# Kernel tuning notes

Hardware: AMD Instinct MI355X
Metric: run time of the kernel (lower is better)

Reference implementation:

```python
"""One layer of a hybrid diffusion / flow-matching backbone over latent tokens, with an un-noised context prefix.

Each layer has two sub-layers that share the residual stream.
  1. A token-mixer sub-layer with parallel head groups (Hymba style). One combined input projection
     feeds two mixers: 12 grouped-query attention heads and 4 Fourier channel groups. Their outputs
     are concatenated and sent through one output projection.
  2. A squared-ReLU MLP.
Both sub-layers use pre-RMSNorm, adaLN shift/scale/gate and plain residual adds. A final RMSNorm is applied.

Inputs:
  x     (BATCH, SEQ, D_MODEL)      noisy latent tokens (flattened grid, GRID_W columns)
  c     (BATCH, D_MODEL)           conditioning vector
  ctx   (BATCH, CTX_LEN, D_MODEL)  context token sequence
  c_ctx (D_MODEL,)                 learned constant conditioning vector for context tokens
  per-layer weights stacked over DEPTH
Output:
  (BATCH, SEQ, D_MODEL) latent stream after the final RMSNorm.
"""
import jax, jax.numpy as jnp
from jax import lax

D_MODEL = 2048
BATCH = 4
SEQ = 2048
DEPTH = 1

GRID_W = 64
CTX_LEN = 256
HEAD_DIM = 128
N_Q_HEADS = 12
N_KV_HEADS = 4
Q_PER_KV = N_Q_HEADS // N_KV_HEADS
N_FOURIER_GROUPS = 4
FOURIER_GROUP_DIM = 128
ATTN_WIDTH = N_Q_HEADS * HEAD_DIM
KV_WIDTH = N_KV_HEADS * HEAD_DIM
FOURIER_WIDTH = N_FOURIER_GROUPS * FOURIER_GROUP_DIM
IN_WIDTH = ATTN_WIDTH + 2 * KV_WIDTH + FOURIER_WIDTH
MIX_WIDTH = ATTN_WIDTH + FOURIER_WIDTH
D_FF = 4 * D_MODEL
Q_BLOCK = 128
ROPE_THETA = 10000.0
ROPE_AXIS_DIM = HEAD_DIM // 2
N_MOD = 6
EPS = 1e-6


def rmsnorm(x, g):
    xf = x.astype(jnp.float32)
    y = xf * lax.rsqrt(jnp.mean(xf * xf, axis=-1, keepdims=True) + EPS)
    return (y * g.astype(jnp.float32)).astype(x.dtype)


def modulate(h, shift, scale):
    return h * (1.0 + scale) + shift


def axial_rope_tables(rows):
    t = jnp.arange(rows * GRID_W)
    row = (t // GRID_W).astype(jnp.float32)
    col = (t % GRID_W).astype(jnp.float32)
    inv = ROPE_THETA ** (-jnp.arange(0, ROPE_AXIS_DIM, 2, dtype=jnp.float32) / ROPE_AXIS_DIM)
    ang_r = row[:, None, None] * inv
    ang_c = col[:, None, None] * inv
    return (jnp.cos(ang_r), jnp.sin(ang_r), jnp.cos(ang_c), jnp.sin(ang_c))


def rotate(x, cos, sin):
    half = x.shape[-1] // 2
    x1, x2 = x[..., :half], x[..., half:]
    return jnp.concatenate([x1 * cos - x2 * sin, x2 * cos + x1 * sin], axis=-1)


def apply_axial_rope(x, tabs):
    cr, sr, cc, sc = tabs
    xf = x.astype(jnp.float32)
    y = jnp.concatenate([rotate(xf[..., :ROPE_AXIS_DIM], cr, sr),
                         rotate(xf[..., ROPE_AXIS_DIM:], cc, sc)], axis=-1)
    return y.astype(x.dtype)


def heads(t, n):
    return t.reshape(t.shape[:-1] + (n, HEAD_DIM))


def gqa_scores_out(qblk, k_f, v_f):
    s = jnp.einsum('bqkgd,bnkd->bkgqn', qblk.astype(jnp.float32), k_f) * (HEAD_DIM ** -0.5)
    p = jax.nn.softmax(s, axis=-1)
    return jnp.einsum('bkgqn,bnkd->bqkgd', p, v_f)


def latent_attention(q, k, v, kc, vc):
    B, S = q.shape[0], q.shape[1]
    nblk = S // Q_BLOCK
    k_f = jnp.concatenate([kc, k], axis=1).astype(jnp.float32)
    v_f = jnp.concatenate([vc, v], axis=1).astype(jnp.float32)
    qb = q.reshape(B, nblk, Q_BLOCK, N_KV_HEADS, Q_PER_KV, HEAD_DIM)
    qb = jnp.moveaxis(qb, 1, 0)
    out = lax.map(lambda qblk: gqa_scores_out(qblk, k_f, v_f), qb)
    out = jnp.moveaxis(out, 0, 1).reshape(B, S, ATTN_WIDTH)
    return out.astype(q.dtype)


def context_attention(qc, kc, vc):
    B, L = qc.shape[0], qc.shape[1]
    qb = qc.reshape(B, L, N_KV_HEADS, Q_PER_KV, HEAD_DIM)
    o = gqa_scores_out(qb, kc.astype(jnp.float32), vc.astype(jnp.float32))
    return o.reshape(B, L, ATTN_WIDTH).astype(qc.dtype)


def fourier_mix(u, w_f):
    B, N = u.shape[0], u.shape[1]
    ug = u.reshape(B, N, N_FOURIER_GROUPS, FOURIER_GROUP_DIM).astype(jnp.float32)
    f = jnp.fft.fft2(ug, axes=(1, 3), norm='ortho').real
    y = jnp.einsum('bngc,gcd->bngd', f, w_f.astype(jnp.float32))
    return y.reshape(B, N, FOURIER_WIDTH).astype(u.dtype)


def split_proj(p):
    q = p[..., :ATTN_WIDTH]
    k = p[..., ATTN_WIDTH:ATTN_WIDTH + KV_WIDTH]
    v = p[..., ATTN_WIDTH + KV_WIDTH:ATTN_WIDTH + 2 * KV_WIDTH]
    u = p[..., ATTN_WIDTH + 2 * KV_WIDTH:]
    return q, k, v, u


def sq_relu_mlp(h, w1, w2):
    a = jax.nn.relu(h @ w1)
    return (a * a) @ w2


def hybrid_layer(x, ctx, mod_lat, mod_ctx, g1, w_in, q_g, k_g, w_f, w_out, g2, w1, w2, tabs, update_ctx):
    sh1, sc1, gt1, sh2, sc2, gt2 = jnp.split(mod_lat, N_MOD, axis=-1)
    csh1, csc1, cgt1, csh2, csc2, cgt2 = jnp.split(mod_ctx, N_MOD, axis=-1)

    hc = modulate(rmsnorm(ctx, g1), csh1, csc1)
    if update_ctx:
        qc, kc, vc, uc = split_proj(hc @ w_in)
    else:
        kv = hc @ w_in[:, ATTN_WIDTH:ATTN_WIDTH + 2 * KV_WIDTH]
        kc, vc = kv[..., :KV_WIDTH], kv[..., KV_WIDTH:]
    kc = rmsnorm(heads(kc, N_KV_HEADS), k_g)
    vc = heads(vc, N_KV_HEADS)

    h = modulate(rmsnorm(x, g1), sh1, sc1)
    q, k, v, u = split_proj(h @ w_in)
    q = apply_axial_rope(rmsnorm(heads(q, N_Q_HEADS), q_g), tabs)
    k = apply_axial_rope(rmsnorm(heads(k, N_KV_HEADS), k_g), tabs)
    v = heads(v, N_KV_HEADS)
    attn = latent_attention(q, k, v, kc, vc)
    four = fourier_mix(u, w_f)
    x = x + gt1 * (jnp.concatenate([attn, four], axis=-1) @ w_out)

    h2 = modulate(rmsnorm(x, g2), sh2, sc2)
    x = x + gt2 * sq_relu_mlp(h2, w1, w2)

    if update_ctx:
        qc = rmsnorm(heads(qc, N_Q_HEADS), q_g)
        attn_c = context_attention(qc, kc, vc)
        four_c = fourier_mix(uc, w_f)
        ctx = ctx + cgt1 * (jnp.concatenate([attn_c, four_c], axis=-1) @ w_out)
        hc2 = modulate(rmsnorm(ctx, g2), csh2, csc2)
        ctx = ctx + cgt2 * sq_relu_mlp(hc2, w1, w2)
    return x, ctx


def setup_inputs(seed: int = 0) -> dict:
    key = jax.random.key(seed)
    ks = jax.random.split(key, 16)
    f32 = jnp.float32
    n = lambda k, shape, s: jax.random.normal(k, shape, f32) * s
    return {
        "x": n(ks[0], (BATCH, SEQ, D_MODEL), 1.0),
        "c": n(ks[1], (BATCH, D_MODEL), 1.0),
        "ctx": n(ks[2], (BATCH, CTX_LEN, D_MODEL), 1.0),
        "c_ctx": n(ks[3], (D_MODEL,), 1.0),
        "w_ada": n(ks[4], (DEPTH, D_MODEL, N_MOD * D_MODEL), D_MODEL ** -0.5),
        "b_ada": n(ks[5], (DEPTH, N_MOD * D_MODEL), 0.02),
        "norm1_g": 1.0 + n(ks[6], (DEPTH, D_MODEL), 0.02),
        "w_in": n(ks[7], (DEPTH, D_MODEL, IN_WIDTH), D_MODEL ** -0.5),
        "q_norm_g": 1.0 + n(ks[8], (DEPTH, HEAD_DIM), 0.02),
        "k_norm_g": 1.0 + n(ks[9], (DEPTH, HEAD_DIM), 0.02),
        "w_fourier": n(ks[10], (DEPTH, N_FOURIER_GROUPS, FOURIER_GROUP_DIM, FOURIER_GROUP_DIM), FOURIER_GROUP_DIM ** -0.5),
        "w_out": n(ks[11], (DEPTH, MIX_WIDTH, D_MODEL), MIX_WIDTH ** -0.5),
        "norm2_g": 1.0 + n(ks[12], (DEPTH, D_MODEL), 0.02),
        "w_mlp1": n(ks[13], (DEPTH, D_MODEL, D_FF), D_MODEL ** -0.5),
        "w_mlp2": n(ks[14], (DEPTH, D_FF, D_MODEL), D_FF ** -0.5),
        "final_norm_g": 1.0 + n(ks[15], (D_MODEL,), 0.02),
    }


def reference(x, c, ctx, c_ctx, w_ada, b_ada, norm1_g, w_in, q_norm_g, k_norm_g, w_fourier,
              w_out, norm2_g, w_mlp1, w_mlp2, final_norm_g):
    ROWS = x.shape[1] // GRID_W
    tabs = axial_rope_tables(ROWS)
    silu_c = jax.nn.silu(c)
    silu_cc = jax.nn.silu(c_ctx)
    for layer in range(DEPTH):
        mod_lat = (silu_c @ w_ada[layer] + b_ada[layer])[:, None, :]
        mod_ctx = (silu_cc @ w_ada[layer] + b_ada[layer])[None, None, :]
        x, ctx = hybrid_layer(x, ctx, mod_lat, mod_ctx, norm1_g[layer], w_in[layer],
                              q_norm_g[layer], k_norm_g[layer], w_fourier[layer], w_out[layer],
                              norm2_g[layer], w_mlp1[layer], w_mlp2[layer], tabs,
                              update_ctx=(layer < DEPTH - 1))
    return rmsnorm(x, final_norm_g)
```

## Files before the change

kernel.hip:

```cpp
#include <hip/hip_runtime.h>
#include <hip/hip_bf16.h>
#include <hip/hip_cooperative_groups.h>
#include <cstdio>
#include <cstdint>
namespace cg = cooperative_groups;

#ifndef PROBE
#define PROBE 0
#endif
#define LAS __attribute__((address_space(3)))
typedef unsigned short bf16_t;
typedef short bf16x8 __attribute__((ext_vector_type(8)));
typedef short s16x4 __attribute__((ext_vector_type(4)));
typedef float f32x4 __attribute__((ext_vector_type(4)));
typedef float f32x16 __attribute__((ext_vector_type(16)));
typedef unsigned u32x4 __attribute__((ext_vector_type(4)));
typedef unsigned u32x2 __attribute__((ext_vector_type(2)));

constexpr int DM = 2048, NB = 4, SEQ = 2048, CTXL = 256, HD = 128, NQH = 12, NKVH = 4;
constexpr int AW = 1536, KVW = 512, FW = 512, INW = 3072, DFF = 8192, NMOD6 = 6 * DM;
constexpr int MTOK = NB * SEQ, MCTX = NB * CTXL, SKV = SEQ + CTXL;
constexpr float EPS = 1e-6f;

constexpr size_t MiB = 1u << 20;
constexpr size_t WS_MOD = 0;
constexpr size_t WS_BAR = 245760;
constexpr size_t WS_CTL_BYTES = 262144;
constexpr size_t WS_GT = 1 * MiB;
constexpr size_t WS_WIN = 2 * MiB;
constexpr size_t WS_WOUT = 14 * MiB;
constexpr size_t WS_W1 = 22 * MiB;
constexpr size_t WS_W2 = 54 * MiB;
constexpr size_t WS_DFT = 86 * MiB;
constexpr size_t WS_H2 = 102 * MiB;
constexpr size_t WS_H = 134 * MiB;
constexpr size_t WS_Q = 170 * MiB;
constexpr size_t WS_K = 194 * MiB;
constexpr size_t WS_V = 203 * MiB;
constexpr size_t WS_U = 212 * MiB;
constexpr size_t WS_ZT = 220 * MiB;
constexpr size_t WS_MIX = 236 * MiB;
constexpr size_t WS_A1 = 134 * MiB;
constexpr size_t WS_END = 268 * MiB;

constexpr int LDS_BYTES = 131072 + 1024;

struct Params { const float* in[16]; float* out; unsigned char* ws; };
enum { I_X = 0, I_C, I_CTX, I_CCTX, I_WADA, I_BADA, I_G1, I_WIN, I_QG, I_KG, I_WF, I_WOUT, I_G2, I_W1, I_W2, I_GF };

__device__ __forceinline__ unsigned cvt_pk_bf16(float lo, float hi) { unsigned r; asm("v_cvt_pk_bf16_f32 %0, %1, %2" : "=v"(r) : "v"(lo), "v"(hi)); return r; }
__device__ __forceinline__ float bf2f(bf16_t v) { return __uint_as_float(((unsigned)v) << 16); }
__device__ __forceinline__ bf16_t f2bf(float f) { return (bf16_t)(cvt_pk_bf16(f, 0.f) & 0xffffu); }
__device__ __forceinline__ float wave_sum(float v) {
#pragma unroll
    for (int o = 1; o < 64; o <<= 1) v += __shfl_xor(v, o);
    return v;
}
#define LDS_WAIT() asm volatile("s_waitcnt lgkmcnt(0)" ::: "memory")

constexpr int BM = 256, BK = 64, HALF = 128, HTB = HALF * BK * 2, NXCD = 8, WGM = 8;
__device__ __forceinline__ int lds_byte(int r, int c) { const int st = (r >> 4) * 2 + (c >> 5), rr = r & 15, cc = c & 31, ob = rr * 64 + cc * 2; return st * 1024 + (ob ^ (((ob >> 9) & 1) << 5)); }
__device__ __forceinline__ void stage_rc(int b, int& R, int& C) { const int st = b / 1024, sb = b % 1024, swz = sb ^ (((sb >> 9) & 1) << 5); R = (st >> 1) * 16 + swz / 64; C = (st & 1) * 32 + (swz % 64) / 2; }
__device__ __forceinline__ int perm32(int rho) { const int n = rho >> 4, i = rho & 15; return 8 * (i >> 2) + 4 * n + (i & 3); }

struct Unit { int pm, pn; const char* a; const char* b; };
enum { G_IN = 0, G_F1, G_F2, G_OUT, G_UP, G_DOWN };

__device__ __forceinline__ void remap_tile(int L, int nM, int nN, int& pm, int& pn) {
    const int nwg = nM * nN; int wgid = L;
    { const int q = nwg / NXCD, r = nwg % NXCD, xcd = wgid % NXCD, off = wgid / NXCD; wgid = (xcd < r ? xcd * (q + 1) : r * (q + 1) + (xcd - r) * q) + off; }
    const int nig = WGM * nN, gid = wgid / nig, fm = gid * WGM, gsz = (nM - fm) < WGM ? (nM - fm) : WGM;
    pm = fm + ((wgid % nig) % gsz); pn = (wgid % nig) / gsz;
}

__device__ __forceinline__ bool get_unit(const unsigned char* ws, int mode, int i, int G, int c, Unit& u) {
    const long L = (long)i * G + c;
    switch (mode) {
    case G_IN: {
        if (L >= 400) return false;
        if (L < 384) remap_tile((int)L, 32, 12, u.pm, u.pn);
        else { const int idx = (int)L - 384; u.pm = 32 + (idx >> 2); u.pn = 6 + (idx & 3); }
        u.a = (const char*)ws + WS_H + (size_t)u.pm * 256 * DM * 2; u.b = (const char*)ws + WS_WIN + (size_t)u.pn * 256 * DM * 2; return true; }
    case G_F1: {
        if (L >= 128) return false;
        const int g = (int)L >> 5; u.pm = g; u.pn = (int)L & 31;
        u.a = (const char*)ws + WS_GT + (size_t)g * 256 * 128 * 2; u.b = (const char*)ws + WS_U + ((size_t)u.pn * 256 * FW + g * 128) * 2; return true; }
    case G_F2: {
        if (L >= 64) return false;
        const int b = (int)L >> 4, pm = ((int)L >> 1) & 7, pn = (int)L & 1; u.pm = b * 8 + pm; u.pn = pn;
        u.a = (const char*)ws + WS_DFT + (size_t)pm * 256 * 4096 * 2; u.b = (const char*)ws + WS_ZT + ((size_t)(b * 512 + pn * 256) * 4096) * 2; return true; }
    case G_OUT: {
        if (L >= 256) return false;
        remap_tile((int)L, 32, 8, u.pm, u.pn);
        u.a = (const char*)ws + WS_MIX + (size_t)u.pm * 256 * DM * 2; u.b = (const char*)ws + WS_WOUT + (size_t)u.pn * 256 * DM * 2; return true; }
    case G_UP: {
        if (L >= 1024) return false;
        remap_tile((int)L, 32, 32, u.pm, u.pn);
        u.a = (const char*)ws + WS_H2 + (size_t)u.pm * 256 * DM * 2; u.b = (const char*)ws + WS_W1 + (size_t)u.pn * 256 * DM * 2; return true; }
    default: {
        if (L >= 256) return false;
        remap_tile((int)L, 32, 8, u.pm, u.pn);
        u.a = (const char*)ws + WS_A1 + (size_t)u.pm * 256 * DFF * 2; u.b = (const char*)ws + WS_W2 + (size_t)u.pn * 256 * DFF * 2; return true; }
    }
}

__device__ __forceinline__ void gemm_epilogue(const Params& P, int mode, const f32x4 (&acc)[2][2][4][2], const Unit& u, int wr, int wc, int fr, int fq) {
    unsigned char* ws = P.ws;
    if (mode == G_OUT || mode == G_DOWN) {
        const float* resid = (mode == G_OUT) ? P.in[I_X] : P.out;
        const float* gate = (const float*)(ws + WS_MOD) + (size_t)(u.pm >> 3) * NMOD6 + (mode == G_OUT ? 2 * DM : 5 * DM);
        const int col0 = u.pn * 256 + wc * 32 + 4 * fq;
        f32x4 gv[2][2];
#pragma unroll
        for (int bj = 0; bj < 2; ++bj)
#pragma unroll
            for (int n = 0; n < 2; ++n) gv[bj][n] = *(const f32x4*)(gate + col0 + bj * HALF + n * 16);
#pragma unroll
        for (int ai = 0; ai < 2; ++ai)
#pragma unroll
            for (int m = 0; m < 4; ++m) {
                const size_t off = (size_t)(u.pm * 256 + ai * HALF + wr * 64 + m * 16 + fr) * DM + col0;
#pragma unroll
                for (int bj = 0; bj < 2; ++bj)
#pragma unroll
                    for (int n = 0; n < 2; ++n) {
                        const f32x4 r = *(const f32x4*)(resid + off + bj * HALF + n * 16);
                        *(f32x4*)(P.out + off + bj * HALF + n * 16) = r + gv[bj][n] * acc[ai][bj][m][n];
                    }
            }
        return;
    }
    bf16_t* base; size_t ld, aistride;
    if (mode == G_IN) {
        const int pm = u.pm, pn = u.pn;
        if (pn < 6) { base = (bf16_t*)(ws + WS_Q) + (size_t)pm * 256 * AW + pn * 256; ld = AW; }
        else if (pn < 10) {
            const size_t krow0 = (pm < 32) ? (size_t)(pm >> 3) * SKV + CTXL + (size_t)(pm & 7) * 256 : (size_t)(pm - 32) * SKV;
            base = (bf16_t*)(ws + (pn < 8 ? WS_K : WS_V)) + krow0 * KVW + ((pn - 6) & 1) * 256; ld = KVW; }
        else { base = (bf16_t*)(ws + WS_U) + (size_t)pm * 256 * FW + (pn - 10) * 256; ld = FW; }
        aistride = 128 * ld;
    } else if (mode == G_F1) {
        const int g = u.pm, b = u.pn >> 3, s0 = (u.pn & 7) * 256;
        base = (bf16_t*)(ws + WS_ZT) + ((size_t)(b * 512 + g * 128) * 4096 + s0); ld = 4096; aistride = 2048;
    } else if (mode == G_F2) {
        base = (bf16_t*)(ws + WS_MIX) + (size_t)u.pm * 256 * DM + AW + u.pn * 256; ld = DM; aistride = 128 * ld;
    } else {
        base = (bf16_t*)(ws + WS_A1) + (size_t)u.pm * 256 * DFF + u.pn * 256; ld = DFF; aistride = 128 * ld;
    }
    const bool relu2 = (mode == G_UP);
    bf16_t* p0 = base + (size_t)(wr * 64 + fr) * ld + wc * 32 + 8 * fq;
#pragma unroll
    for (int ai = 0; ai < 2; ++ai)
#pragma unroll
        for (int m = 0; m < 4; ++m) {
            bf16_t* rowp = p0 + ai * aistride + (size_t)(m * 16) * ld;
#pragma unroll
            for (int bj = 0; bj < 2; ++bj) {
                f32x4 v0 = acc[ai][bj][m][0], v1 = acc[ai][bj][m][1];
                if (relu2) {
#pragma unroll
                    for (int e = 0; e < 4; ++e) { const float a = fmaxf(v0[e], 0.f), b = fmaxf(v1[e], 0.f); v0[e] = a * a; v1[e] = b * b; }
                }
                u32x4 w; w.x = cvt_pk_bf16(v0[0], v0[1]); w.y = cvt_pk_bf16(v0[2], v0[3]); w.z = cvt_pk_bf16(v1[0], v1[1]); w.w = cvt_pk_bf16(v1[2], v1[3]);
                *(u32x4*)(rowp + bj * HALF) = w;
            }
        }
}

__device__ __forceinline__ void gemm_phase(LAS unsigned char* lds, const Params& P, const int mode, const int G, const int c) {
    int tid_ = threadIdx.x; asm volatile("" : "+v"(tid_));
    const int tid = tid_, wid = __builtin_amdgcn_readfirstlane(tid >> 6), lane = tid & 63, wr = wid >> 2, wc = wid & 3, fr = lane & 15, fq = lane >> 4;
    int lda, ldb, K; bool perm = true;
    switch (mode) {
    case G_IN: lda = DM; ldb = DM; K = DM; break;
    case G_F1: lda = 128; ldb = FW; K = 128; break;
    case G_F2: lda = 4096; ldb = 4096; K = 4096; break;
    case G_OUT: lda = DM; ldb = DM; K = DM; perm = false; break;
    case G_UP: lda = DM; ldb = DM; K = DM; break;
    default: lda = DFF; ldb = DFF; K = DFF; perm = false; break;
    }
// ... 79 lines not shown
#undef PG8_WAIT_L
#undef PG8_BAR
#undef PG8_SCHED
}

namespace att {
constexpr int D = 128, NW = 8, QBLK = 32, KVBLK = 64;
constexpr float SCALE = 0.088388347648318440f;
constexpr float THR = 8.f;
constexpr int LDQ = AW, LDK = KVW, LDO = DM;
constexpr size_t SHM_V = KVBLK * D * 2, SHM_K = KVBLK * D * 2, SHM_ATTN = 2 * SHM_V + 2 * SHM_K + NW * 64 * 4;
#define KSWZ(row, colB) ((row) * 256 + ((colB) ^ (((row) & 7) << 4)))
#define SBAR() __builtin_amdgcn_sched_barrier(0)
__device__ __forceinline__ int crow(int r, int hi) { return (r & 3) + 8 * (r >> 2) + 4 * hi; }
__device__ __forceinline__ unsigned cvtpk(float lo, float hi) { unsigned r; asm volatile("v_cvt_pk_bf16_f32 %0, %1, %2" : "=v"(r) : "v"(lo), "v"(hi)); return r; }
__device__ __forceinline__ bf16x8 ld8(const bf16_t* p) { return *reinterpret_cast<const bf16x8*>(p); }

__device__ __forceinline__ void partialSM(f32x16& p0, f32x16& p1, float& m_reg, float& mn, float& alpha) {
  constexpr float C = SCALE * 1.4426950408889634f;
  float pmax = p0[0];
#pragma unroll
  for (int r = 1; r < 16; ++r) pmax = fmaxf(pmax, p0[r]);
#pragma unroll
  for (int r = 0; r < 16; ++r) pmax = fmaxf(pmax, p1[r]);
  { auto rr = __builtin_amdgcn_permlane32_swap(__float_as_uint(pmax), __float_as_uint(pmax), false, false);
    pmax = fmaxf(__uint_as_float(rr[0]), __uint_as_float(rr[1])); }
  if (__builtin_expect(__all(pmax - m_reg <= THR / SCALE), 1)) { mn = m_reg; alpha = 1.f; }
  else { mn = fmaxf(m_reg, pmax); alpha = __builtin_amdgcn_exp2f((m_reg - mn) * C); m_reg = mn; }
  float mnC = -mn * C;
#pragma unroll
  for (int r = 0; r < 16; ++r) p0[r] = fmaf(p0[r], C, mnC);
#pragma unroll
  for (int r = 0; r < 16; ++r) p1[r] = fmaf(p1[r], C, mnC);
#pragma unroll
  for (int r = 0; r < 16; ++r) p0[r] = __builtin_amdgcn_exp2f(p0[r]);
}
__device__ __forceinline__ void finishSM(f32x16& p0, f32x16& p1, float alpha, float& l_reg, bf16x8& pa0, bf16x8& pa1, bf16x8& pa2, bf16x8& pa3) {
#pragma unroll
  for (int r = 0; r < 16; ++r) p1[r] = __builtin_amdgcn_exp2f(p1[r]);
  float ps = 0;
#pragma unroll
  for (int r = 0; r < 16; ++r) ps += p0[r];
#pragma unroll
  for (int r = 0; r < 16; ++r) ps += p1[r];
  { auto rr = __builtin_amdgcn_permlane32_swap(__float_as_uint(ps), __float_as_uint(ps), false, false);
    ps = __uint_as_float(rr[0]) + __uint_as_float(rr[1]); }
  l_reg = l_reg * alpha + ps;
#define PK4(P, BASE, OUT) do { unsigned a0 = cvtpk(P[BASE + 0], P[BASE + 1]), a1 = cvtpk(P[BASE + 2], P[BASE + 3]);   \
    unsigned b0 = cvtpk(P[BASE + 4], P[BASE + 5]), b1 = cvtpk(P[BASE + 6], P[BASE + 7]);                              \
    auto r0 = __builtin_amdgcn_permlane32_swap(a0, b0, false, false); auto r1 = __builtin_amdgcn_permlane32_swap(a1, b1, false, false); \
    u32x4 w = {r0[0], r1[0], r0[1], r1[1]}; OUT = *reinterpret_cast<bf16x8*>(&w); } while (0)
  PK4(p0, 0, pa0); PK4(p0, 8, pa1); PK4(p1, 0, pa2); PK4(p1, 8, pa3);
#undef PK4
}
__device__ __forceinline__ void qkt(f32x16& p0, f32x16& p1, const bf16_t* Ks, const bf16x8* qr, int r32, int hi) {
  p0 = f32x16{}; p1 = f32x16{};
#pragma unroll
  for (int d0 = 0; d0 < 8; ++d0) { int cb = (d0 * 16 + hi * 8) * 2;
    bf16x8 b0 = *reinterpret_cast<const bf16x8*>((const char*)Ks + KSWZ(r32, cb));
    bf16x8 b1 = *reinterpret_cast<const bf16x8*>((const char*)Ks + KSWZ(32 + r32, cb));
    p0 = __builtin_amdgcn_mfma_f32_32x32x16_bf16(b0, qr[d0], p0, 0, 0, 0);
    p1 = __builtin_amdgcn_mfma_f32_32x32x16_bf16(b1, qr[d0], p1, 0, 0, 0); }
}
__device__ __forceinline__ int v_st(int k, int c) { const int kk = (k & ~0xC) | ((k & 4) << 1) | ((k & 8) >> 1); return ((kk >> 3) * 4 + (c >> 5)) * 512 + ((kk & 7) * 32 + (c & 31)) * 2; }
__device__ __forceinline__ int v_rd_base(int lane) { return ((lane & 3) << 3) | (((lane >> 2) & 3) << 6) | (((lane >> 4) & 1) << 5) | (((lane >> 5) & 1) << 8); }
constexpr int v_rd_off(int d0, int ks, int half) { return d0 * 512 + ks * 4096 + half * 2048; }
template <int OFF> __device__ __forceinline__ s16x4 tr_read(int vb) {
  s16x4 r; asm volatile("ds_read_b64_tr_b16 %0, %1 offset:%2" : "=&v"(r) : "v"(vb), "i"(OFF) : "memory"); return r;
}
template <int D0> __device__ __forceinline__ void pv_one(f32x16& od, int vb, bf16x8 pa0, bf16x8 pa1, bf16x8 pa2, bf16x8 pa3) {
  const s16x4 l0 = tr_read<v_rd_off(D0, 0, 0)>(vb), h0 = tr_read<v_rd_off(D0, 0, 1)>(vb), l1 = tr_read<v_rd_off(D0, 1, 0)>(vb), h1 = tr_read<v_rd_off(D0, 1, 1)>(vb);
  const s16x4 l2 = tr_read<v_rd_off(D0, 2, 0)>(vb), h2 = tr_read<v_rd_off(D0, 2, 1)>(vb), l3 = tr_read<v_rd_off(D0, 3, 0)>(vb), h3 = tr_read<v_rd_off(D0, 3, 1)>(vb);
  asm volatile("s_waitcnt lgkmcnt(0)" ::: "memory"); SBAR();
#define PK(L, H) (bf16x8){L[0], L[1], L[2], L[3], H[0], H[1], H[2], H[3]}
  od = __builtin_amdgcn_mfma_f32_32x32x16_bf16(pa0, PK(l0, h0), od, 0, 0, 0);
  od = __builtin_amdgcn_mfma_f32_32x32x16_bf16(pa1, PK(l1, h1), od, 0, 0, 0);
  od = __builtin_amdgcn_mfma_f32_32x32x16_bf16(pa2, PK(l2, h2), od, 0, 0, 0);
  od = __builtin_amdgcn_mfma_f32_32x32x16_bf16(pa3, PK(l3, h3), od, 0, 0, 0);
#undef PK
}
__device__ __forceinline__ void pv_d0(f32x16* o, int vb, bf16x8 pa0, bf16x8 pa1, bf16x8 pa2, bf16x8 pa3) {
  pv_one<0>(o[0], vb, pa0, pa1, pa2, pa3); pv_one<1>(o[1], vb, pa0, pa1, pa2, pa3); pv_one<2>(o[2], vb, pa0, pa1, pa2, pa3); pv_one<3>(o[3], vb, pa0, pa1, pa2, pa3);
}

__device__ __forceinline__ void attn_dense_body(const bf16_t* __restrict__ Qb, const bf16_t* __restrict__ Kh, const bf16_t* __restrict__ Vh,
                                                bf16_t* __restrict__ Ob, int seq, char* lds) {
  int tid_ = threadIdx.x; asm volatile("" : "+v"(tid_));
  const int tid = tid_, wid = tid >> 6, lane = tid & 63, r32 = lane & 31, hi = lane >> 5;
  bf16_t* V_lds = (bf16_t*)lds; bf16_t* K_lds = (bf16_t*)(lds + 2 * SHM_V);
  float* ws = (float*)(lds + 2 * SHM_V + 2 * SHM_K) + wid * 64; float* li_l = ws; float* al_l = ws + 32;
  float m_reg = -1e30f, l_reg = 0; f32x16 o[4] = {}; bf16x8 qr[8];
  const bf16_t* Qw = Qb + (long)(wid * QBLK + r32) * LDQ + hi * 8;
#pragma unroll
  for (int d0 = 0; d0 < 8; ++d0) qr[d0] = ld8(Qw + d0 * 16);
  const int sr = tid >> 4, sc = (tid & 15) * 8, vst0 = v_st(sr, sc), vst1 = v_st(32 + sr, sc);
  const int vb0 = (int)(uintptr_t)V_lds + v_rd_base(lane);
  struct { bf16x8 vs0, vs1, ks0, ks1; } sr_[2];
#define SLOAD(i, k0) do { sr_[i].vs0 = ld8(&Vh[(long)((k0) + sr) * LDK + sc]); sr_[i].vs1 = ld8(&Vh[(long)((k0) + 32 + sr) * LDK + sc]); \
    sr_[i].ks0 = ld8(&Kh[(long)((k0) + sr) * LDK + sc]); sr_[i].ks1 = ld8(&Kh[(long)((k0) + 32 + sr) * LDK + sc]); } while (0)
#define SWRITE(b, i) do { *(bf16x8*)((char*)V_lds + (b) * SHM_V + vst0) = sr_[i].vs0;          \
    *(bf16x8*)((char*)V_lds + (b) * SHM_V + vst1) = sr_[i].vs1; int kc = sc * 2;               \
    *(bf16x8*)((char*)K_lds + (b) * SHM_K + KSWZ(sr, kc)) = sr_[i].ks0;                       \
    *(bf16x8*)((char*)K_lds + (b) * SHM_K + KSWZ(32 + sr, kc)) = sr_[i].ks1; } while (0)
#define SWAIT() asm volatile("s_waitcnt vmcnt(4)" ::: "memory")
#define RESC(a) do { if (__any((a) < 1.f)) { if (hi == 0) al_l[r32] = (a); asm volatile("s_waitcnt lgkmcnt(0)" ::: "memory"); \
    _Pragma("unroll") for (int d = 0; d < 4; ++d) _Pragma("unroll") for (int r = 0; r < 16; ++r) o[d][r] *= al_l[crow(r, hi)]; } } while (0)
  f32x16 pA0, pA1, pB0, pB1; float mnA, mnB, alA, alB; bf16x8 pa0, pa1, pa2, pa3; const int NT = seq / KVBLK;
  constexpr int SE = 0, SO = 1;
  SLOAD(SE, 0); asm volatile("s_waitcnt vmcnt(0)" ::: "memory"); SWRITE(0, SE); __syncthreads();
  qkt(pA0, pA1, K_lds, qr, r32, hi); partialSM(pA0, pA1, m_reg, mnA, alA);
  SLOAD(SO, KVBLK); if (2 < NT) SLOAD(SE, 2 * KVBLK);
  SWAIT(); SWRITE(1, SO); __syncthreads();
  for (int j = 1; j + 1 < NT; j += 2) {
    SBAR(); qkt(pB0, pB1, (bf16_t*)((char*)K_lds + SHM_K), qr, r32, hi);
    finishSM(pA0, pA1, alA, l_reg, pa0, pa1, pa2, pa3); SBAR();
    SLOAD(SO, (j + 2) * KVBLK); SBAR();
    pv_d0(o, vb0, pa0, pa1, pa2, pa3); partialSM(pB0, pB1, m_reg, mnB, alB);
    __syncthreads(); SWAIT(); SWRITE(0, SE);
    RESC(alB); __syncthreads();
    SBAR(); qkt(pA0, pA1, K_lds, qr, r32, hi);
    finishSM(pB0, pB1, alB, l_reg, pa0, pa1, pa2, pa3); SBAR();
    if (j + 3 < NT) SLOAD(SE, (j + 3) * KVBLK); SBAR();
    pv_d0(o, vb0 + (int)SHM_V, pa0, pa1, pa2, pa3); partialSM(pA0, pA1, m_reg, mnA, alA);
    __syncthreads(); SWAIT(); SWRITE(1, SO);
    RESC(alA); __syncthreads();
  }
  SBAR(); qkt(pB0, pB1, (bf16_t*)((char*)K_lds + SHM_K), qr, r32, hi);
  finishSM(pA0, pA1, alA, l_reg, pa0, pa1, pa2, pa3); SBAR();
  pv_d0(o, vb0, pa0, pa1, pa2, pa3); partialSM(pB0, pB1, m_reg, mnB, alB);
  __syncthreads(); RESC(alB);
  finishSM(pB0, pB1, alB, l_reg, pa0, pa1, pa2, pa3); SBAR();
  pv_d0(o, vb0 + (int)SHM_V, pa0, pa1, pa2, pa3);
  if (hi == 0) li_l[r32] = l_reg; asm volatile("s_waitcnt lgkmcnt(0)" ::: "memory");
  float rli[16];
#pragma unroll
  for (int r = 0; r < 16; ++r) rli[r] = __builtin_amdgcn_rcpf(li_l[crow(r, hi)]);
  bf16_t* Ow = Ob + (long)(wid * QBLK) * LDO;
#pragma unroll
  for (int r = 0; r < 16; ++r) { int orow = crow(r, hi);
#pragma unroll
    for (int d0 = 0; d0 < 4; ++d0) Ow[(long)orow * LDO + d0 * 32 + r32] = f2bf(o[d0][r] * rli[r]); }
  __syncthreads();
#undef SLOAD
#undef SWRITE
#undef SWAIT
#undef RESC
}
#undef KSWZ
#undef SBAR
}

__device__ __forceinline__ void transpose_item(const float* __restrict__ W, int K, int N, bf16_t* __restrict__ WT, LAS float* scr, int item, int lane) {
    const int nblk = N / 32, kb = item / nblk, nb = item % nblk, k0 = 64 * kb, n0 = 32 * nb;
#pragma unroll 8
    for (int i = 0; i < 32; ++i) { const int kk = 2 * i + (lane >> 5); scr[kk * 33 + (lane & 31)] = W[(size_t)(k0 + kk) * N + n0 + (lane & 31)]; }
    LDS_WAIT();
    const int c = lane & 7;
#pragma unroll
    for (int j = 0; j < 4; ++j) { const int n = (lane >> 3) + 8 * j; const LAS float* s = scr + (8 * c) * 33 + n;
        u32x4 o; o.x = cvt_pk_bf16(s[0 * 33], s[1 * 33]); o.y = cvt_pk_bf16(s[2 * 33], s[3 * 33]); o.z = cvt_pk_bf16(s[4 * 33], s[5 * 33]); o.w = cvt_pk_bf16(s[6 * 33], s[7 * 33]);
        *(u32x4*)(WT + (size_t)(n0 + n) * K + k0 + 8 * c) = o; }
    LDS_WAIT();
}

__device__ __forceinline__ void phase0(const Params& P, LAS unsigned char* lds, int G, bool do_ada) {
    int tid_ = threadIdx.x; asm volatile("" : "+v"(tid_));
    const int tid = tid_, wid = tid >> 6, lane = tid & 63;
    unsigned char* ws = P.ws;
    if (do_ada) {
        LAS float* sl = (LAS float*)lds;
        for (int i = tid; i < 5 * DM; i += 512) { const float v = (i < 4 * DM) ? P.in[I_C][i] : P.in[I_CCTX][i - 4 * DM]; sl[i] = v / (1.f + expf(-v)); }
        __syncthreads();
        LAS float* red = (LAS float*)(lds + 40960);
        float* mod = (float*)(ws + WS_MOD);
        const float* w_ada = P.in[I_WADA];
        for (int it = blockIdx.x; it < 768; it += G) {
            const int cc = it % 48, kc = it / 48;
            const int kb = kc * 128 + wid * 16;
            const float* wp = w_ada + (size_t)kb * NMOD6 + cc * 256 + lane * 4;
            f32x4 acc[5];
#pragma unroll
            for (int r = 0; r < 5; ++r) acc[r] = (f32x4){0.f, 0.f, 0.f, 0.f};
#pragma unroll
            for (int i = 0; i < 16; ++i) {
                const f32x4 wv = *(const f32x4*)(wp + (size_t)i * NMOD6);
#pragma unroll
                for (int r = 0; r < 5; ++r) { const float s = sl[r * DM + kb + i]; acc[r] += wv * s; }
            }
#pragma unroll
            for (int r = 0; r < 5; ++r) *(LAS f32x4*)(red + (wid * 5 + r) * 256 + lane * 4) = acc[r];
            __syncthreads();
            if (tid < 320) {
                const int r = tid >> 6, q = tid & 63;
                f32x4 s = (f32x4){0.f, 0.f, 0.f, 0.f};
#pragma unroll
                for (int w = 0; w < 8; ++w) s += *(const LAS f32x4*)(red + (w * 5 + r) * 256 + q * 4);
                if (kc == 0) s += *(const f32x4*)(P.in[I_BADA] + cc * 256 + q * 4);
                float* dst = mod + (size_t)r * NMOD6 + cc * 256 + q * 4;
                unsafeAtomicAdd(dst + 0, s[0]); unsafeAtomicAdd(dst + 1, s[1]); unsafeAtomicAdd(dst + 2, s[2]); unsafeAtomicAdd(dst + 3, s[3]);
            }
            __syncthreads();
        }
    }
    {
        LAS float* scr = (LAS float*)(lds + wid * 8448);
        const int gw = blockIdx.x * 8 + wid, NGW = G * 8;
        constexpr int I_A = (DM / 64) * (INW / 32), I_B = (DM / 64) * (DM / 32), I_C1 = (DM / 64) * (DFF / 32), I_D = (DFF / 64) * (DM / 32);
        for (int it = gw; it < I_A + I_B + I_C1 + I_D; it += NGW) {
            int r = it;
            if (r < I_A) { transpose_item(P.in[I_WIN], DM, INW, (bf16_t*)(ws + WS_WIN), scr, r, lane); continue; } r -= I_A;
            if (r < I_B) { transpose_item(P.in[I_WOUT], DM, DM, (bf16_t*)(ws + WS_WOUT), scr, r, lane); continue; } r -= I_B;
            if (r < I_C1) { transpose_item(P.in[I_W1], DM, DFF, (bf16_t*)(ws + WS_W1), scr, r, lane); continue; } r -= I_C1;
            transpose_item(P.in[I_W2], DFF, DM, (bf16_t*)(ws + WS_W2), scr, r, lane);
        }
        __syncthreads();
    }
    {
        LAS float* ct = (LAS float*)lds;
        for (int j = tid; j < 2048; j += 512) ct[j] = cospif((float)j * (1.0f / 1024.0f));
        __syncthreads();
        bf16_t* dft = (bf16_t*)(ws + WS_DFT);
        for (int idx = blockIdx.x * 512 + tid; idx < 2048 * 512; idx += G * 512) {
            const int k = idx >> 9, n0 = (idx & 511) * 8, part = n0 >> 11, nn = n0 & 2047;
            float v[8];
#pragma unroll
            for (int e = 0; e < 8; ++e) { const int j = (k * (nn + e)) & 2047; v[e] = ct[part ? ((j - 512) & 2047) : j]; }
            u32x4 o; o.x = cvt_pk_bf16(v[0], v[1]); o.y = cvt_pk_bf16(v[2], v[3]); o.z = cvt_pk_bf16(v[4], v[5]); o.w = cvt_pk_bf16(v[6], v[7]);
            *(u32x4*)(dft + (size_t)k * 4096 + n0) = o;
        }
        bf16_t* gt = (bf16_t*)(ws + WS_GT);
        const float* wf = P.in[I_WF];
        for (int idx = blockIdx.x * 512 + tid; idx < 4 * 2 * 128 * 128; idx += G * 512) {
            const int d = idx & 127, cch = (idx >> 7) & 127, part = (idx >> 14) & 1, g = idx >> 15;
            float sum = 0.f;
            for (int l = 0; l < 128; ++l) {
                const int j = (cch * l) & 127;
                const float cs = part ? -ct[((j - 32) & 127) * 16] : ct[j * 16];
                sum += cs * wf[(size_t)(g * 128 + l) * 128 + d];
            }
            gt[(size_t)((g * 2 + part) * 128 + d) * 128 + cch] = f2bf(sum * (1.0f / 512.0f));
        }
    }
}

template <int MODE> __device__ __forceinline__ void rows_pass(const Params& P, int G) {
    int tid_ = threadIdx.x; asm volatile("" : "+v"(tid_));
    const int tid = tid_, wid = tid >> 6, lane = tid & 63;
    const int gw = blockIdx.x * 8 + wid, NGW = G * 8;
    const int nrows = (MODE == 0) ? (MTOK + MCTX) : MTOK;
    const float* mod = (const float*)(P.ws + WS_MOD);
    const float* gain = P.in[MODE == 0 ? I_G1 : (MODE == 1 ? I_G2 : I_GF)];
    for (int r = gw; r < nrows; r += NGW) {
        const float* src; int mr;
        if (MODE == 0) { if (r < MTOK) { src = P.in[I_X] + (size_t)r * DM; mr = r >> 11; } else { src = P.in[I_CTX] + (size_t)(r - MTOK) * DM; mr = 4; } }
        else { src = P.out + (size_t)r * DM; mr = r >> 11; }
        f32x4 v[8]; float ss = 0.f;
#pragma unroll
        for (int j = 0; j < 8; ++j) { v[j] = *(const f32x4*)(src + (lane + 64 * j) * 4); ss += (v[j].x * v[j].x + v[j].y * v[j].y) + (v[j].z * v[j].z + v[j].w * v[j].w); }
        const float rstd = rsqrtf(wave_sum(ss) * (1.0f / DM) + EPS);
#pragma unroll
        for (int j = 0; j < 8; ++j) {
            const int col = (lane + 64 * j) * 4;
            const f32x4 g = *(const f32x4*)(gain + col);
            f32x4 y = v[j] * rstd * g;
            if (MODE == 2) { *(f32x4*)(P.out + (size_t)r * DM + col) = y; }
            else {
                const float* mrow = mod + (size_t)mr * NMOD6 + (MODE == 0 ? 0 : 3 * DM);
                const f32x4 sh = *(const f32x4*)(mrow + col), sc = *(const f32x4*)(mrow + DM + col);
                y = y * (1.0f + sc) + sh;
                u32x2 o; o.x = cvt_pk_bf16(y.x, y.y); o.y = cvt_pk_bf16(y.z, y.w);
                bf16_t* dst = (bf16_t*)(P.ws + (MODE == 0 ? WS_H : WS_H2)) + (size_t)r * DM + col;
                *(u32x2*)dst = o;
            }
        }
    }
}

__device__ __forceinline__ void qk_norm_rope(const Params& P, int G) {
    int tid_ = threadIdx.x; asm volatile("" : "+v"(tid_));
    const int tid = tid_, wid = tid >> 6, lane = tid & 63, sub = lane >> 5, i = lane & 31;
    const int gw = blockIdx.x * 8 + wid, NGW = G * 8;
    const float inv = powf(10000.0f, -(float)(2 * i) / 64.0f);
    constexpr int NQ = MTOK * NQH, NK = NB * SKV * NKVH;
    for (int it = gw; it < (NQ + NK) / 2; it += NGW) {
        const int hr = it * 2 + sub;
        bf16_t* p; const float* g; int pos; bool rope;
        if (hr < NQ) { const int row = hr / NQH, h = hr - row * NQH; p = (bf16_t*)(P.ws + WS_Q) + (size_t)row * AW + h * HD; g = P.in[I_QG]; pos = row & (SEQ - 1); rope = true; }
        else { const int r2 = hr - NQ, kr = r2 >> 2, h = r2 & 3; p = (bf16_t*)(P.ws + WS_K) + (size_t)kr * KVW + h * HD; g = P.in[I_KG]; const int t = kr % SKV; rope = t >= CTXL; pos = t - CTXL; }
        float x0 = bf2f(p[i]), x1 = bf2f(p[i + 32]), x2 = bf2f(p[64 + i]), x3 = bf2f(p[96 + i]);
        float ss = (x0 * x0 + x1 * x1) + (x2 * x2 + x3 * x3);
#pragma unroll
        for (int o = 1; o < 32; o <<= 1) ss += __shfl_xor(ss, o);
        const float rstd = rsqrtf(ss * (1.0f / HD) + EPS);
        x0 *= rstd * g[i]; x1 *= rstd * g[i + 32]; x2 *= rstd * g[64 + i]; x3 *= rstd * g[96 + i];
        if (rope) {
            const float ar = (float)(pos >> 6) * inv, ac = (float)(pos & 63) * inv;
            const float cr = cosf(ar), sr = sinf(ar), cc = cosf(ac), sc = sinf(ac);
            const float y0 = x0 * cr - x1 * sr, y1 = x1 * cr + x0 * sr, y2 = x2 * cc - x3 * sc, y3 = x3 * cc + x2 * sc;
            x0 = y0; x1 = y1; x2 = y2; x3 = y3;
        }
        p[i] = f2bf(x0); p[i + 32] = f2bf(x1); p[64 + i] = f2bf(x2); p[96 + i] = f2bf(x3);
    }
}

__device__ __forceinline__ void attention_phase(const Params& P, unsigned char* lds, int G) {
    const int c = blockIdx.x;
    for (int j = 0;; ++j) {
        int au;
        if (G == 256) { if (c < 64) { if (j > 0) break; au = c; } else { au = 64 + (c - 64) + 192 * j; } }
        else au = c + G * j;
        if (au >= NB * NQH * 8) break;
        const int qb = au & 7, bh = au >> 3, h = bh % NQH, b = bh / NQH;
        const bf16_t* Qb = (const bf16_t*)(P.ws + WS_Q) + (size_t)(b * SEQ + qb * 256) * AW + h * HD;
        const bf16_t* Kh = (const bf16_t*)(P.ws + WS_K) + (size_t)b * SKV * KVW + (h / 3) * HD;
        const bf16_t* Vh = (const bf16_t*)(P.ws + WS_V) + (size_t)b * SKV * KVW + (h / 3) * HD;
        bf16_t* Ob = (bf16_t*)(P.ws + WS_MIX) + (size_t)(b * SEQ + qb * 256) * DM + h * HD;
        att::attn_dense_body(Qb, Kh, Vh, Ob, SKV, (char*)lds);
    }
}


#define XB_TMO      128
#define XB_XCNT(j)  (256  + 64 * (j))
#define XB_XSUB(j)  (1280 + 64 * (j))
#define XB_XGEN(j)  (2304 + 64 * (j))
#define XB_TOP      3328
#define XB_TOPGEN   3392
#define XCD_BAR_WORDS 3456
#define XB_SPIN_CAP (1u << 22)
__device__ __forceinline__ unsigned xb_ld(unsigned* p)              { return __hip_atomic_load(p, __ATOMIC_RELAXED, __HIP_MEMORY_SCOPE_AGENT); }
__device__ __forceinline__ unsigned xb_add(unsigned* p, unsigned v) { return __hip_atomic_fetch_add(p, v, __ATOMIC_RELAXED, __HIP_MEMORY_SCOPE_AGENT); }
__device__ __forceinline__ unsigned xb_xcc_id() { return (unsigned)__builtin_amdgcn_s_getreg((3 << 11) | 20) & 0xFu; }
#define XB_SPIN(cond, bar) do { unsigned _sp = 0; while (cond) { __builtin_amdgcn_s_sleep(1); \
    if ((++_sp & 255u) == 0u) { if (xb_ld(&(bar)[XB_TMO])) break; if (_sp > XB_SPIN_CAP) { atomicAdd(&(bar)[XB_TMO], 1u); break; } } } } while (0)
struct XcdBarrier { unsigned* bar; unsigned x; volatile LAS unsigned* st; };
__device__ __forceinline__ XcdBarrier xcd_barrier_post(unsigned* bar, volatile LAS unsigned* st) {
    XcdBarrier b; b.bar = bar; b.x = xb_xcc_id(); b.st = st;
    if (threadIdx.x == 0) (void)xb_add(&bar[XB_XCNT(b.x)], 1u);
    return b;
}
__device__ __forceinline__ void xcd_barrier_complete(unsigned* bar, unsigned x, unsigned& nloc, unsigned& nx) {
    const unsigned G = gridDim.x * gridDim.y * gridDim.z;
    unsigned sum, cnt, mine, sp = 0u;
    for (;;) {
        sum = 0u; cnt = 0u; mine = 0u;
#pragma unroll
        for (unsigned j = 0; j < 16; ++j) { const unsigned c = xb_ld(&bar[XB_XCNT(j)]); sum += c; cnt += (c > 0u) ? 1u : 0u; mine = (j == x) ? c : mine; }
        if (sum == G) break;
        __builtin_amdgcn_s_sleep(1);
        if ((++sp & 255u) == 0u) { if (xb_ld(&bar[XB_TMO])) break; if (sp > XB_SPIN_CAP) { atomicAdd(&bar[XB_TMO], 1u); break; } }
    }
    nloc = mine > 0u ? mine : 1u; nx = cnt > 0u ? cnt : 1u;
}
__device__ __forceinline__ void xcd_barrier(const XcdBarrier& b) {
    asm volatile("s_waitcnt vmcnt(0)" ::: "memory");
    __syncthreads();
    if (threadIdx.x == 0) {
        unsigned* bar = b.bar;
        __builtin_amdgcn_s_waitcnt(0);
        unsigned nloc = b.st[0], nx = b.st[1];
        if (nloc == 0u) { xcd_barrier_complete(bar, b.x, nloc, nx); b.st[0] = nloc; b.st[1] = nx; }
        const unsigned old = xb_add(&bar[XB_XSUB(b.x)], 1u);
        const unsigned gen = old / nloc;
        if (old + 1u == (gen + 1u) * nloc) {
            __builtin_amdgcn_fence(__ATOMIC_RELEASE, "agent");
            asm volatile("s_waitcnt vmcnt(0)" ::: "memory");
            const unsigned og = xb_add(&bar[XB_TOP], 1u);
            const unsigned tg = og / nx;
            if (og + 1u == (tg + 1u) * nx) xb_add(&bar[XB_TOPGEN], 1u);
            else XB_SPIN(xb_ld(&bar[XB_TOPGEN]) == tg, bar);
            __builtin_amdgcn_fence(__ATOMIC_ACQUIRE, "agent");
            xb_add(&bar[XB_XGEN(b.x)], 1u);
            asm volatile("s_waitcnt vmcnt(0)" ::: "memory");
        } else {
            XB_SPIN(xb_ld(&bar[XB_XGEN(b.x)]) == gen, bar);
            __builtin_amdgcn_fence(__ATOMIC_ACQUIRE, "agent");
            asm volatile("s_waitcnt vmcnt(0)" ::: "memory");
        }
    }
    __syncthreads();
}

__global__ void __launch_bounds__(512, 2) fwd_megakernel(Params P) {
    extern __shared__ __attribute__((aligned(16))) unsigned char lds[];
    cg::grid_group grid = cg::this_grid();
    const int G = gridDim.x, c = blockIdx.x;
    LAS unsigned char* l3 = (LAS unsigned char*)lds;
    volatile LAS unsigned* misc = (volatile LAS unsigned*)(l3 + 131072);
    if (threadIdx.x < 64) misc[threadIdx.x] = 0u;
    __syncthreads();
    XcdBarrier xbar = xcd_barrier_post((unsigned*)(P.ws + WS_BAR), misc + 8);
#pragma nounroll
    for (int ph = 0; ph < 10; ++ph) {
        int gm = -1;
        switch (ph) {
#if PROBE == 2
        case 0: phase0(P, l3, G, true); __syncthreads(); phase0(P, l3, G, false); break;
#else
        case 0: phase0(P, l3, G, true); break;
#endif
        case 1: rows_pass<0>(P, G); break;
        case 2: gm = G_IN; break;
        case 3: qk_norm_rope(P, G); gm = G_F1; break;
        case 4: gm = G_F2; break;
        case 5: gm = G_OUT; break;
        case 6: rows_pass<1>(P, G); break;
        case 7: gm = G_UP; break;
        case 8: gm = G_DOWN; break;
        default: rows_pass<2>(P, G); break;
        }
#ifndef NO_GEMM
        if (gm >= 0) gemm_phase(l3, P, gm, G, c);
#endif
#ifndef NO_ATT
        if (ph == 4) attention_phase(P, lds, G);
#endif
#if PROBE == 3
        if (ph == 7) { __syncthreads(); gemm_phase(l3, P, gm, G, c); }
#endif
#if PROBE == 4
        if (ph == 4) { __syncthreads(); gemm_phase(l3, P, gm, G, c); attention_phase(P, lds, G); }
#endif
#if PROBE == 1
        if (ph < 9) xcd_barrier(xbar);
#endif
        if (ph == 0) grid.sync();
        else if (ph < 9) xcd_barrier(xbar);
    }
}

extern "C" void kernel_launch(void* const* d_in, const int* in_sizes, int n_in, void* d_out, int out_size, void* d_ws, size_t ws_size, hipStream_t stream) {
    static int grid_blocks = 0;
    if (grid_blocks == 0) {
        if (n_in != 16 || out_size != MTOK * DM || ws_size < WS_END) { fprintf(stderr, "kernel_launch: unexpected shapes (n_in %d out %d ws %zu)\n", n_in, out_size, ws_size); grid_blocks = -1; return; }
        int dev = 0, cus = 0, per_cu = 0;
        (void)hipGetDevice(&dev);
        (void)hipDeviceGetAttribute(&cus, hipDeviceAttributeMultiprocessorCount, dev);
        if (hipFuncSetAttribute((const void*)fwd_megakernel, hipFuncAttributeMaxDynamicSharedMemorySize, LDS_BYTES) != hipSuccess) { fprintf(stderr, "kernel_launch: hipFuncSetAttribute failed\n"); grid_blocks = -1; return; }
        if (hipOccupancyMaxActiveBlocksPerMultiprocessor(&per_cu, (const void*)fwd_megakernel, 512, LDS_BYTES) != hipSuccess || per_cu < 1) { fprintf(stderr, "kernel_launch: occupancy query failed (%d)\n", per_cu); per_cu = 1; }
        (void)hipGetLastError();
        grid_blocks = cus;
    }
    if (grid_blocks < 0) return;
    (void)hipMemsetAsync((char*)d_ws + WS_MOD, 0, WS_CTL_BYTES, stream);
    Params p{};
    for (int i = 0; i < 16; ++i) p.in[i] = (const float*)d_in[i];
    p.out = (float*)d_out; p.ws = (unsigned char*)d_ws;
    void* args[] = {&p};
    hipError_t e = hipLaunchCooperativeKernel((const void*)fwd_megakernel, dim3(grid_blocks), dim3(512), args, LDS_BYTES, stream);
    if (e != hipSuccess) fprintf(stderr, "cooperative launch failed: %s (grid %d)\n", hipGetErrorString(e), grid_blocks);
}
#ifdef TEST_KERNELS
__global__ void __launch_bounds__(512, 2) t_att(Params P) { extern __shared__ __attribute__((aligned(16))) unsigned char lds[]; attention_phase(P, lds, gridDim.x); }
__global__ void __launch_bounds__(512, 2) t_gemm(Params P, int mode) { extern __shared__ __attribute__((aligned(16))) unsigned char lds[]; gemm_phase((LAS unsigned char*)lds, P, mode, gridDim.x, blockIdx.x); }
__global__ void __launch_bounds__(512, 2) t_gemm_up(Params P) { extern __shared__ __attribute__((aligned(16))) unsigned char lds[]; gemm_phase((LAS unsigned char*)lds, P, G_UP, gridDim.x, blockIdx.x); }
__global__ void __launch_bounds__(512, 2) t_gemm_out(Params P) { extern __shared__ __attribute__((aligned(16))) unsigned char lds[]; gemm_phase((LAS unsigned char*)lds, P, G_OUT, gridDim.x, blockIdx.x); }
#endif
```

Baseline: 1.104 ms.

## Defer MLP weight transposes into later phases to overlap with GEMM and attention

The fp32-to-bf16 transposes of the two MLP weight matrices move out of the prologue phase. W1 is now transposed by otherwise idle blocks during the input-projection GEMM phase, and W2 by the blocks freed from attention during the attention phase. The transpose loads are vectorised and software-pipelined, the Fourier-table reduction loop is unrolled, and the prologue grid.sync is replaced by the cheaper XCD barrier. The changes rely on block-count-specific work splits (144 and 64 block partitions at G==256). They also assume the GEMM and attention phases leave those blocks free, and contention on those blocks could lengthen their phases.

```diff
diff --git a/kernel.hip b/kernel.hip
--- a/kernel.hip
+++ b/kernel.hip
@@ -8,6 +8,8 @@
 #ifndef PROBE
 #define PROBE 0
 #endif
+#define W1_IN_P0 0
+#define W2_IN_P0 0
 #define LAS __attribute__((address_space(3)))
 typedef unsigned short bf16_t;
 typedef short bf16x8 __attribute__((ext_vector_type(8)));
@@ -25,7 +27,8 @@
 constexpr size_t MiB = 1u << 20;
 constexpr size_t WS_MOD = 0;
 constexpr size_t WS_BAR = 245760;
-constexpr size_t WS_CTL_BYTES = 262144;
+constexpr size_t WS_QCTR = 245760 + 16384;
+constexpr size_t WS_CTL_BYTES = 262144 + 4096;
 constexpr size_t WS_GT = 1 * MiB;
 constexpr size_t WS_WIN = 2 * MiB;
 constexpr size_t WS_WOUT = 14 * MiB;
@@ -411,8 +414,12 @@
 
 __device__ __forceinline__ void transpose_item(const float* __restrict__ W, int K, int N, bf16_t* __restrict__ WT, LAS float* scr, int item, int lane) {
     const int nblk = N / 32, kb = item / nblk, nb = item % nblk, k0 = 64 * kb, n0 = 32 * nb;
-#pragma unroll 8
-    for (int i = 0; i < 32; ++i) { const int kk = 2 * i + (lane >> 5); scr[kk * 33 + (lane & 31)] = W[(size_t)(k0 + kk) * N + n0 + (lane & 31)]; }
+    const int kr = lane >> 3, n4 = (lane & 7) * 4;
+    f32x4 v[8];
+#pragma unroll
+    for (int i = 0; i < 8; ++i) v[i] = *(const f32x4*)(W + (size_t)(k0 + 8 * i + kr) * N + n0 + n4);
+#pragma unroll
+    for (int i = 0; i < 8; ++i) { LAS float* d = scr + (8 * i + kr) * 33 + n4; d[0] = v[i].x; d[1] = v[i].y; d[2] = v[i].z; d[3] = v[i].w; }
     LDS_WAIT();
     const int c = lane & 7;
 #pragma unroll
@@ -420,6 +427,36 @@
         u32x4 o; o.x = cvt_pk_bf16(s[0 * 33], s[1 * 33]); o.y = cvt_pk_bf16(s[2 * 33], s[3 * 33]); o.z = cvt_pk_bf16(s[4 * 33], s[5 * 33]); o.w = cvt_pk_bf16(s[6 * 33], s[7 * 33]);
         *(u32x4*)(WT + (size_t)(n0 + n) * K + k0 + 8 * c) = o; }
     LDS_WAIT();
+}
+__device__ __forceinline__ void transpose_share(const float* __restrict__ W, int K, int N, bf16_t* __restrict__ WT, int w, int nw, LAS unsigned char* lds) {
+    int tid_ = threadIdx.x; asm volatile("" : "+v"(tid_));
+    const int wid = tid_ >> 6, lane = tid_ & 63;
+    LAS float* scr = (LAS float*)(lds + wid * 8448);
+    const int nitems = (K / 64) * (N / 32), nblk = N / 32;
+    const int kr = lane >> 3, n4 = (lane & 7) * 4, c = lane & 7;
+    int it = w * 8 + wid;
+    if (it >= nitems) return;
+    f32x4 v[8];
+    { const int kb = it / nblk, nb = it % nblk;
+#pragma unroll
+      for (int i = 0; i < 8; ++i) v[i] = *(const f32x4*)(W + (size_t)(64 * kb + 8 * i + kr) * N + 32 * nb + n4); }
+    for (;;) {
+        const int kb = it / nblk, nb = it % nblk, k0 = 64 * kb, n0 = 32 * nb;
+#pragma unroll
+        for (int i = 0; i < 8; ++i) { LAS float* d = scr + (8 * i + kr) * 33 + n4; d[0] = v[i].x; d[1] = v[i].y; d[2] = v[i].z; d[3] = v[i].w; }
+        const int nx = it + nw; const bool more = nx < nitems;
+        if (more) { const int kb2 = nx / nblk, nb2 = nx % nblk;
+#pragma unroll
+            for (int i = 0; i < 8; ++i) v[i] = *(const f32x4*)(W + (size_t)(64 * kb2 + 8 * i + kr) * N + 32 * nb2 + n4); }
+        LDS_WAIT();
+#pragma unroll
+        for (int j = 0; j < 4; ++j) { const int n = (lane >> 3) + 8 * j; const LAS float* s = scr + (8 * c) * 33 + n;
+            u32x4 o; o.x = cvt_pk_bf16(s[0 * 33], s[1 * 33]); o.y = cvt_pk_bf16(s[2 * 33], s[3 * 33]); o.z = cvt_pk_bf16(s[4 * 33], s[5 * 33]); o.w = cvt_pk_bf16(s[6 * 33], s[7 * 33]);
+            *(u32x4*)(WT + (size_t)(n0 + n) * K + k0 + 8 * c) = o; }
+        LDS_WAIT();
+        if (!more) break;
+        it = nx;
+    }
 }
 
 __device__ __forceinline__ void phase0(const Params& P, LAS unsigned char* lds, int G, bool do_ada) {
@@ -465,11 +502,11 @@
         LAS float* scr = (LAS float*)(lds + wid * 8448);
         const int gw = blockIdx.x * 8 + wid, NGW = G * 8;
         constexpr int I_A = (DM / 64) * (INW / 32), I_B = (DM / 64) * (DM / 32), I_C1 = (DM / 64) * (DFF / 32), I_D = (DFF / 64) * (DM / 32);
-        for (int it = gw; it < I_A + I_B + I_C1 + I_D; it += NGW) {
+        for (int it = gw; it < I_A + I_B + (W1_IN_P0 ? I_C1 : 0) + (W2_IN_P0 ? I_D : 0); it += NGW) {
             int r = it;
             if (r < I_A) { transpose_item(P.in[I_WIN], DM, INW, (bf16_t*)(ws + WS_WIN), scr, r, lane); continue; } r -= I_A;
             if (r < I_B) { transpose_item(P.in[I_WOUT], DM, DM, (bf16_t*)(ws + WS_WOUT), scr, r, lane); continue; } r -= I_B;
-            if (r < I_C1) { transpose_item(P.in[I_W1], DM, DFF, (bf16_t*)(ws + WS_W1), scr, r, lane); continue; } r -= I_C1;
+            if (W1_IN_P0) { if (r < I_C1) { transpose_item(P.in[I_W1], DM, DFF, (bf16_t*)(ws + WS_W1), scr, r, lane); continue; } r -= I_C1; }
             transpose_item(P.in[I_W2], DFF, DM, (bf16_t*)(ws + WS_W2), scr, r, lane);
         }
         __syncthreads();
@@ -492,6 +529,7 @@
         for (int idx = blockIdx.x * 512 + tid; idx < 4 * 2 * 128 * 128; idx += G * 512) {
             const int d = idx & 127, cch = (idx >> 7) & 127, part = (idx >> 14) & 1, g = idx >> 15;
             float sum = 0.f;
+#pragma unroll 16
             for (int l = 0; l < 128; ++l) {
                 const int j = (cch * l) & 127;
                 const float cs = part ? -ct[((j - 32) & 127) * 16] : ct[j * 16];
@@ -566,7 +604,7 @@
     const int c = blockIdx.x;
     for (int j = 0;; ++j) {
         int au;
-        if (G == 256) { if (c < 64) { if (j > 0) break; au = c; } else { au = 64 + (c - 64) + 192 * j; } }
+        if (G == 256) { if (c < 64 || j > 1) break; au = (c - 64) + 192 * j; }
         else au = c + G * j;
         if (au >= NB * NQH * 8) break;
         const int qb = au & 7, bh = au >> 3, h = bh % NQH, b = bh / NQH;
@@ -674,6 +712,10 @@
 #ifndef NO_ATT
         if (ph == 4) attention_phase(P, lds, G);
 #endif
+        if (!W1_IN_P0 && ph == 2) { if (G != 256) transpose_share(P.in[I_W1], DM, DFF, (bf16_t*)(P.ws + WS_W1), c, G * 8, l3);
+                                    else if (c >= 144) transpose_share(P.in[I_W1], DM, DFF, (bf16_t*)(P.ws + WS_W1), c - 144, 112 * 8, l3); }
+        if (!W2_IN_P0 && ph == 4) { if (G != 256) transpose_share(P.in[I_W2], DFF, DM, (bf16_t*)(P.ws + WS_W2), c, G * 8, l3);
+                                    else if (c < 64) transpose_share(P.in[I_W2], DFF, DM, (bf16_t*)(P.ws + WS_W2), c, 64 * 8, l3); }
 #if PROBE == 3
         if (ph == 7) { __syncthreads(); gemm_phase(l3, P, gm, G, c); }
 #endif
@@ -683,8 +725,8 @@
 #if PROBE == 1
         if (ph < 9) xcd_barrier(xbar);
 #endif
-        if (ph == 0) grid.sync();
-        else if (ph < 9) xcd_barrier(xbar);
+        if (G == 0x7fffffff) grid.sync();
+        if (ph < 9) xcd_barrier(xbar);
     }
 }
 
```

After: 1.042 ms. 5.6% less time.
